# Performance work log

Hardware: AMD Instinct MI355X
Metric: run time of the kernel (lower is better)

## Reference

```python
import math
import jax
import jax.numpy as jnp
from jax import lax
import numpy as np

D_MODEL = 1024
BATCH = 8
SEQ = 2048
DEPTH = 2

GRID_W = 64
CTX_LEN = 256
N_BRANCH = 4
D_BRANCH = D_MODEL // N_BRANCH
S5_GROUP = 16
S5_GROUPS = D_BRANCH // S5_GROUP
S5_STATE = 64
HG_HEAD = 64
HG_HEADS = D_BRANCH // HG_HEAD
HG_CHUNK = 16
RET_HEAD = 64
RET_HEADS = D_BRANCH // RET_HEAD
RET_CHUNK = 64
ROPE_BASE = 10000.0
RW_HEAD = 64
RW_HEADS = D_BRANCH // RW_HEAD
RW_LORA = 16
RW_SHIFT_W = 3 * D_BRANCH + 4 * RW_LORA
LN_EPS = 1e-5
RMS_EPS = 1e-6
RW_GN_EPS = 64e-5
DEEPNORM_ALPHA = (2 * DEPTH) ** 0.25
DEEPNORM_BETA = (8 * DEPTH) ** -0.25
IN_WIDTHS = (D_BRANCH, D_BRANCH,
             D_BRANCH, 2 * D_BRANCH, D_BRANCH, D_BRANCH,
             D_BRANCH, D_BRANCH, D_BRANCH, D_BRANCH,
             RW_SHIFT_W, D_BRANCH,
             N_BRANCH * D_MODEL)
D_IN = sum(IN_WIDTHS)


def layer_norm(x):
    xf = x.astype(jnp.float32)
    mu = xf.mean(-1, keepdims=True)
    var = jnp.square(xf - mu).mean(-1, keepdims=True)
    return ((xf - mu) * lax.rsqrt(var + LN_EPS)).astype(x.dtype)


def rms_norm(x):
    xf = x.astype(jnp.float32)
    return xf * lax.rsqrt(jnp.square(xf).mean(-1, keepdims=True) + RMS_EPS)


def split_heads(a, head_dim):
    return a.reshape(*a.shape[:-1], a.shape[-1] // head_dim, head_dim)


def to_dirs(a):
    return jnp.stack([a, jnp.flip(a, axis=1)])


def flip_bwd(a):
    return jnp.stack([a[0], jnp.flip(a[1], axis=1)])


def from_dirs(a):
    return a[0] + jnp.flip(a[1], axis=1)


def _rope_half(x, pos):
    n = x.shape[-1] // 2
    freqs = ROPE_BASE ** (-jnp.arange(n, dtype=jnp.float32) / n)
    ang = pos.astype(jnp.float32)[:, None] * freqs
    cos = jnp.cos(ang)[:, None, :]
    sin = jnp.sin(ang)[:, None, :]
    x1, x2 = x[..., :n], x[..., n:]
    return jnp.concatenate([x1 * cos - x2 * sin, x1 * sin + x2 * cos], axis=-1)


def rotary_2d(x, rows, cols):
    half = x.shape[-1] // 2
    return jnp.concatenate([_rope_half(x[..., :half], rows), _rope_half(x[..., half:], cols)], axis=-1).astype(x.dtype)


def token_shift_centred(x, mu):
    x_prev = jnp.pad(x[:, :-1], ((0, 0), (1, 0), (0, 0)))
    x_next = jnp.pad(x[:, 1:], ((0, 0), (0, 1), (0, 0)))
    return x + mu[0] * (x_prev - x) + mu[1] * (x_next - x)


def _linear_combine(e1, e2):
    a1, b1 = e1
    a2, b2 = e2
    return a1 * a2, a2 * b1 + b2


def s5_mixer(u, lam_re, lam_im, log_dt, b_re, b_im, c_re, c_im, d_skip, h0):
    bsz, t_len, _ = u.shape
    f32 = jnp.float32
    lam = lax.complex(lam_re.astype(f32), lam_im.astype(f32))
    a_bar = jnp.exp(lam * jnp.exp(log_dt.astype(f32))[..., None])
    b_bar = ((a_bar - 1.0) / lam)[..., None] * lax.complex(b_re.astype(f32), b_im.astype(f32))
    ug = to_dirs(u.astype(f32).reshape(bsz, t_len, S5_GROUPS, S5_GROUP)).astype(jnp.complex64)
    bu = jnp.einsum('dgnp,dbtgp->dbtgn', b_bar, ug)
    bu = bu.at[:, :, 0].add(a_bar[:, None] * h0)
    a_seq = jnp.broadcast_to(a_bar[:, None, None], bu.shape)
    _, h = lax.associative_scan(_linear_combine, (a_seq, bu), axis=2)
    c_mat = lax.complex(c_re.astype(f32), c_im.astype(f32))
    y = jnp.einsum('gpn,btgn->btgp', c_mat, from_dirs(h)).real.reshape(bsz, t_len, D_BRANCH)
    return y + d_skip.astype(f32) * u.astype(f32), h[:, :, -1]


def chunk_state_scan(s0, decay, u):
    def step(s, inp):
        dec, uu = inp
        return dec * s + uu, s
    s_last, starts = lax.scan(step, s0, (jnp.moveaxis(decay, 2, 0), jnp.moveaxis(u, 2, 0)))
    return jnp.moveaxis(starts, 0, 2), s_last


def gla_chunkwise(q, k, v, log_f, s0, chunk):
    nd, bsz, t_len, n_h, _ = q.shape
    n = t_len // chunk
    rs = lambda a: a.reshape(nd, bsz, n, chunk, *a.shape[3:])
    q, k, v, log_f = rs(q), rs(k), rs(v), rs(log_f)
    b = jnp.cumsum(log_f, axis=3)
    causal = jnp.tril(jnp.ones((chunk, chunk), dtype=bool))
    diff = b[:, :, :, :, None] - b[:, :, :, None]
    decay = jnp.exp(jnp.where(causal[:, :, None, None], diff, -jnp.inf))
    attn = jnp.einsum('dbntshk,dbnthk,dbnshk->dbntsh', decay, q, k)
    o = jnp.einsum('dbntsh,dbnshv->dbnthv', attn, v)
    b_last = b[:, :, :, -1]
    u = jnp.einsum('dbnshk,dbnshv->dbnhkv', k * jnp.exp(b_last[:, :, :, None] - b), v)
    starts, s_last = chunk_state_scan(s0, jnp.exp(b_last)[..., None], u)
    o = o + jnp.einsum('dbnthk,dbnhkv->dbnthv', q * jnp.exp(b), starts)
    return o.reshape(nd, bsz, t_len, n_h, v.shape[-1]), s_last


def retention_chunkwise(q, k, v, log_gamma, s0):
    nd, bsz, t_len, n_h, _ = q.shape
    L = RET_CHUNK
    n = t_len // L
    rs = lambda a: a.reshape(nd, bsz, n, L, *a.shape[3:])
    q, k, v = rs(q), rs(k), rs(v)
    pos = jnp.arange(L, dtype=jnp.float32)
    rel = pos[:, None] - pos[None, :]
    dmat = jnp.exp(jnp.where((rel >= 0)[None, :, :, None], rel[None, :, :, None] * log_gamma[:, None, None, :], -jnp.inf))
    attn = jnp.einsum('dbnthk,dbnshk->dbntsh', q, k) * dmat[:, None, None]
    o = jnp.einsum('dbntsh,dbnshv->dbnthv', attn, v)
    q_dec = jnp.exp((pos + 1.0)[None, :, None] * log_gamma[:, None, :])
    k_dec = jnp.exp((L - 1.0 - pos)[None, :, None] * log_gamma[:, None, :])
    u = jnp.einsum('dbnshk,dsh,dbnshv->dbnhkv', k, k_dec, v)
    chunk_dec = jnp.broadcast_to(jnp.exp(L * log_gamma)[:, None, None, :, None, None], (nd, 1, n, n_h, 1, 1))
    starts, s_last = chunk_state_scan(s0, chunk_dec, u)
    o = o + jnp.einsum('dbnthk,dth,dbnhkv->dbnthv', q, q_dec, starts)
    return o.reshape(nd, bsz, t_len, n_h, v.shape[-1]), s_last


def _rwkv7_step(s, inp):
    r, w, k, v, kk, a = inp
    sa = jnp.einsum('dbhvk,dbhk->dbhv', s, -kk)
    s = s * w[..., None, :] + sa[..., None] * (kk * a)[..., None, :] + v[..., None] * k[..., None, :]
    return s, jnp.einsum('dbhvk,dbhk->dbhv', s, r)


def rwkv7_mixer(xs, w0, w2, a0, a2, k_k, k_a, r_k, gn_w, gn_b, s0):
    bsz, t_len, _ = xs.shape
    f32 = jnp.float32
    r, k, v, w_lo, a_lo = jnp.split(xs.astype(f32), [D_BRANCH, 2 * D_BRANCH, 3 * D_BRANCH, 3 * D_BRANCH + 2 * RW_LORA], axis=-1)
    w_lo = w_lo.reshape(bsz, t_len, 2, RW_LORA)
    a_lo = a_lo.reshape(bsz, t_len, 2, RW_LORA)
    lw = -jax.nn.softplus(-(w0[:, None, None] + jnp.einsum('btdr,drc->dbtc', jnp.tanh(w_lo), w2))) - 0.5
    decay = jnp.exp(-jnp.exp(lw))
    iclr = jax.nn.sigmoid(a0[:, None, None] + jnp.einsum('btdr,drc->dbtc', a_lo, a2))
    kk = split_heads(k * k_k, RW_HEAD)
    kk = kk / jnp.maximum(jnp.linalg.norm(kk, axis=-1, keepdims=True), 1e-12)
    k_dir = k[None] * (1.0 + (iclr - 1.0) * k_a)
    hs = lambda a: split_heads(a, RW_HEAD)
    seq = (to_dirs(hs(r)), flip_bwd(hs(decay)), flip_bwd(hs(k_dir)), to_dirs(hs(v)), to_dirs(kk), flip_bwd(hs(iclr)))
    s_last, o = lax.scan(_rwkv7_step, s0, tuple(jnp.moveaxis(a, 2, 0) for a in seq))
    o = from_dirs(jnp.moveaxis(o, 0, 2))
    mu = o.mean(-1, keepdims=True)
    var = jnp.square(o - mu).mean(-1, keepdims=True)
    o = ((o - mu) * lax.rsqrt(var + RW_GN_EPS)).reshape(bsz, t_len, D_BRANCH) * gn_w + gn_b
    bonus = (hs(r[None] * k_dir * r_k).sum(-1, keepdims=True) * hs(v)[None]).sum(0)
    return o + bonus.reshape(bsz, t_len, D_BRANCH), s_last


def zero_states(bsz):
    f32 = jnp.float32
    return (jnp.zeros((2, bsz, S5_GROUPS, S5_STATE), jnp.complex64),
            jnp.zeros((2, bsz, HG_HEADS, HG_HEAD, HG_HEAD), f32),
            jnp.zeros((2, bsz, RET_HEADS, RET_HEAD, RET_HEAD), f32),
            jnp.zeros((2, bsz, RW_HEADS, RW_HEAD, RW_HEAD), f32))


def mixer_layer(h, mod, states, grid, lp):
    f32 = jnp.float32
    bsz, t_len, _ = h.shape
    shift, scale, gate = jnp.split(mod, 3, axis=-1)
    u = layer_norm(h) * (1.0 + scale) + shift
    proj = u @ lp['w_in'] + lp['b_in']
    (s5_u, s5_z, hg_q, hg_f, hg_i, hg_z, rt_q, rt_k, rt_v, rt_z, rw_x, rw_z, gate_logits) = jnp.split(
        proj, np.cumsum(IN_WIDTHS)[:-1].tolist(), axis=-1)
    s5_h0, hg_s0, rt_s0, rw_s0 = states

    y, s5_h = s5_mixer(s5_u, lp['s5_lam_re'], lp['s5_lam_im'], lp['s5_log_dt'], lp['s5_b_re'], lp['s5_b_im'],
                       lp['s5_c_re'], lp['s5_c_im'], lp['s5_d'], s5_h0)
    y = jax.nn.gelu(y)
    y_a = y * jax.nn.sigmoid(y @ lp['s5_glu_w'] + lp['s5_glu_b']) * jax.nn.silu(s5_z)

    lb = lp['hg_lb'][:, None, None]
    fgate = lb + (1.0 - lb) * jax.nn.sigmoid(jnp.moveaxis(hg_f.astype(f32).reshape(bsz, t_len, 2, D_BRANCH), 2, 0))
    hh = lambda a: split_heads(a, HG_HEAD)
    o, hg_s = gla_chunkwise(to_dirs(hh(jax.nn.silu(hg_q))), flip_bwd(hh(1.0 - fgate)), to_dirs(hh(hg_i)),
                            flip_bwd(hh(jnp.log(fgate))), hg_s0, HG_CHUNK)
    y_b = rms_norm(from_dirs(o)).reshape(bsz, t_len, D_BRANCH) * lp['hg_norm_w'] * jax.nn.silu(hg_z)

    q = split_heads(rt_q, RET_HEAD)
    k = split_heads(rt_k, RET_HEAD) * RET_HEAD ** -0.5
    if grid is not None:
        q = rotary_2d(q, grid[0], grid[1])
        k = rotary_2d(k, grid[0], grid[1])
    log_gamma = -jnp.exp(lp['ret_decay'].astype(f32))
    o, rt_s = retention_chunkwise(to_dirs(q), to_dirs(k), to_dirs(split_heads(rt_v, RET_HEAD)), log_gamma, rt_s0)
    y_c = rms_norm(from_dirs(o)).reshape(bsz, t_len, D_BRANCH) * jax.nn.silu(rt_z)

    y_d, rw_s = rwkv7_mixer(token_shift_centred(rw_x, lp['rw_mu']), lp['rw_w0'], lp['rw_w2'], lp['rw_a0'],
                            lp['rw_a2'], lp['rw_kk'], lp['rw_ka'], lp['rw_rk'], lp['rw_gn_w'], lp['rw_gn_b'], rw_s0)
    y_d = y_d * jax.nn.silu(rw_z)

# ... rest of the reference not shown
```

## Files before the change

### kernel.hip

```cpp
#include <hip/hip_runtime.h>
#include <hip/hip_bf16.h>
#include <hip/hip_cooperative_groups.h>
#include <cstdio>
namespace cg = cooperative_groups;

typedef __attribute__((ext_vector_type(8))) short bf16x8;
typedef __attribute__((ext_vector_type(4))) float f32x4;
typedef unsigned short u16;

#define D_ 1024
#define NBATCH 8
#define TT 2304
#define MROWS 18432
#define PC 3904
#define DIN 8000
#define C_S5U 0
#define C_S5Z 256
#define C_HGQ 512
#define C_HGF 768
#define C_HGI 1280
#define C_HGZ 1536
#define C_RTQ 1792
#define C_RTK 2048
#define C_RTV 2304
// ... 51 lines not shown
  x += dppf<0x122>(x);
  x += dppf<0x121>(x);
  return x;
}
__device__ __forceinline__ float wavesum(float x) {
  x = allsum16(x);
  x += __shfl_xor(x, 16, 64);
  x += __shfl_xor(x, 32, 64);
  return x;
}
__device__ __forceinline__ void ld4bf(const u16* p, float (&o)[4]) {
  uint2 v = *(const uint2*)p;
  o[0] = __uint_as_float(v.x << 16); o[1] = __uint_as_float(v.x & 0xffff0000u);
  o[2] = __uint_as_float(v.y << 16); o[3] = __uint_as_float(v.y & 0xffff0000u);
}
__device__ __forceinline__ void st4bf(u16* p, float a, float b, float c, float d) {
  uint2 v; v.x = pack2(a, b); v.y = pack2(c, d);
  *(uint2*)p = v;
}
__device__ __forceinline__ int jmap(int d, int s) { return d == 0 ? s : (s < 256 ? 255 - s : 2559 - s); }
__device__ __forceinline__ bool has_prev(int j) { return j != 0 && j != 256; }
__device__ __forceinline__ bool has_next(int j) { return j != 255 && j != 2303; }

__device__ __forceinline__ const float* hin_ptr(const Params& p, int layer, int row) {
  int b = row / TT, j = row - b * TT;
  if (layer == 0) return j < 256 ? p.in[2] + ((size_t)(b * 256 + j)) * D_ : p.in[0] + ((size_t)(b * 2048 + j - 256)) * D_;
  return j < 256 ? (const float*)(p.ws + OFF_HCTX) + ((size_t)(b * 256 + j)) * D_ : p.out + ((size_t)(b * 2048 + j - 256)) * D_;
}
__device__ __forceinline__ float* hout_ptr(const Params& p, int row) {
  int b = row / TT, j = row - b * TT;
  return j < 256 ? (float*)(p.ws + OFF_HCTX) + ((size_t)(b * 256 + j)) * D_ : p.out + ((size_t)(b * 2048 + j - 256)) * D_;
}
__device__ __forceinline__ int modrow_of(int row) { int b = row / TT, j = row - b * TT; return j < 256 ? 8 : b; }

__device__ void transpose_tile(const float* __restrict__ src, u16* __restrict__ dst, int K, int N, int k0, int n0, float* lds) {
  const int t = tid_();
  __syncthreads();
#pragma unroll
  for (int i = 0; i < 16; i++) {
    int r = i * 4 + (t >> 6), c = t & 63;
    lds[r * 65 + c] = src[(size_t)(k0 + r) * N + n0 + c];
  }
  __syncthreads();
#pragma unroll
  for (int i = 0; i < 16; i++) {
    int r = i * 4 + (t >> 6), c = t & 63;
    dst[(size_t)(n0 + r) * K + k0 + c] = f2bf(lds[c * 65 + r]);
  }
}
__device__ void convert_task(const Params& p, int layer, int task, float* lds) {
  if (task < 2000) {
    int kt = task / 125, nt = task % 125;
    transpose_tile(p.in[6] + (size_t)layer * 1024 * DIN, (u16*)(p.ws + OFF_WINT), 1024, DIN, kt * 64, nt * 64, lds);
  } else if (task < 2256) {
    int q = task - 2000; int br = q >> 6; q &= 63; int kt = q >> 4, nt = q & 15;
    transpose_tile(p.in[31] + ((size_t)layer * 4 + br) * 256 * 1024, (u16*)(p.ws + OFF_WBT) + (size_t)br * 1024 * 256, 256, 1024, kt * 64, nt * 64, lds);
  } else if (task < 2512) {
    int q = task - 2256; int kt = q >> 4, nt = q & 15;
    transpose_tile(p.in[32] + (size_t)layer * 1024 * 1024, (u16*)(p.ws + OFF_WOT), 1024, 1024, kt * 64, nt * 64, lds);
  } else {
    int q = task - 2512; int kt = q >> 2, nt = q & 3;
    transpose_tile(p.in[16] + (size_t)layer * 256 * 256, (u16*)(p.ws + OFF_GLUT), 256, 256, kt * 64, nt * 64, lds);
  }
}
#define N_CONVERT_TASKS 2528

__device__ void mods_task(const Params& p, int task, float* lds) {
  const int t = tid_();
  int layer = task / 48, cgp = task % 48;
  float* sc = lds;
  float* red = lds + 9 * 1024;
  __syncthreads();
  for (int i = t; i < 9 * 1024; i += 256) {
    int r = i >> 10, k = i & 1023;
    float v = r < 8 ? p.in[1][r * 1024 + k] : p.in[3][k];
    sc[i] = siluf_(v);
  }
  __syncthreads();
  int col = cgp * 64 + (t & 63), kq = t >> 6;
  float acc[9];
#pragma unroll
  for (int r = 0; r < 9; r++) acc[r] = 0.f;
  const float* wp = p.in[4] + (size_t)layer * 1024 * 3072 + col;
#pragma unroll 4
  for (int k = kq * 256; k < kq * 256 + 256; k++) {
    float w = wp[(size_t)k * 3072];
#pragma unroll
    for (int r = 0; r < 9; r++) acc[r] += sc[r * 1024 + k] * w;
  }
#pragma unroll
  for (int r = 0; r < 9; r++) red[(kq * 9 + r) * 64 + (t & 63)] = acc[r];
  __syncthreads();
  float* mods = (float*)(p.ws + OFF_MODS);
  for (int i = t; i < 9 * 64; i += 256) {
    int r = i >> 6, c = i & 63;
    float s = red[(0 * 9 + r) * 64 + c] + red[(1 * 9 + r) * 64 + c] + red[(2 * 9 + r) * 64 + c] + red[(3 * 9 + r) * 64 + c];
    int cc = cgp * 64 + c;
    mods[((size_t)layer * 9 + r) * 3072 + cc] = s + p.in[5][layer * 3072 + cc];
  }
}

__device__ void ln_row(const Params& p, int mode, int layer, int row) {
  const int lane = tid_() & 63;
  float v[16];
  if (mode == 0) {
    const float* src = hin_ptr(p, 0, row);
#pragma unroll
    for (int i = 0; i < 4; i++) { float4 q = *(const float4*)(src + i * 256 + lane * 4); v[i*4]=q.x; v[i*4+1]=q.y; v[i*4+2]=q.z; v[i*4+3]=q.w; }
  } else {
    float* src = hout_ptr(p, row);
#pragma unroll
    for (int i = 0; i < 4; i++) { float4 q = *(const float4*)(src + i * 256 + lane * 4); v[i*4]=q.x; v[i*4+1]=q.y; v[i*4+2]=q.z; v[i*4+3]=q.w; }
    float s = 0.f;
#pragma unroll
    for (int i = 0; i < 16; i++) s += v[i];
    float mean = wavesum(s) * (1.f / 1024.f);
    float q2 = 0.f;
#pragma unroll
    for (int i = 0; i < 16; i++) { v[i] -= mean; q2 += v[i] * v[i]; }
    float rstd = rsqrtf(wavesum(q2) * (1.f / 1024.f) + 1e-5f);
    const float* lw = p.in[34] + layer * 1024; const float* lb = p.in[35] + layer * 1024;
#pragma unroll
    for (int i = 0; i < 4; i++) {
      float4 w4 = *(const float4*)(lw + i * 256 + lane * 4), b4 = *(const float4*)(lb + i * 256 + lane * 4);
      v[i*4] = v[i*4] * rstd * w4.x + b4.x; v[i*4+1] = v[i*4+1] * rstd * w4.y + b4.y;
      v[i*4+2] = v[i*4+2] * rstd * w4.z + b4.z; v[i*4+3] = v[i*4+3] * rstd * w4.w + b4.w;
      *(float4*)(src + i * 256 + lane * 4) = make_float4(v[i*4], v[i*4+1], v[i*4+2], v[i*4+3]);
    }
    if (layer == 1) return;
  }
  int ml = mode == 0 ? 0 : 1;
  float s = 0.f;
#pragma unroll
  for (int i = 0; i < 16; i++) s += v[i];
  float mean = wavesum(s) * (1.f / 1024.f);
  float q2 = 0.f;
#pragma unroll
  for (int i = 0; i < 16; i++) { v[i] -= mean; q2 += v[i] * v[i]; }
  float rstd = rsqrtf(wavesum(q2) * (1.f / 1024.f) + 1e-5f);
  const float* md = (const float*)(p.ws + OFF_MODS) + ((size_t)ml * 9 + modrow_of(row)) * 3072;
  u16* up = (u16*)(p.ws + OFF_U) + (size_t)row * 1024;
#pragma unroll
  for (int i = 0; i < 4; i++) {
    float4 sh = *(const float4*)(md + i * 256 + lane * 4), sc = *(const float4*)(md + 1024 + i * 256 + lane * 4);
    st4bf(up + i * 256 + lane * 4, v[i*4] * rstd * (1.f + sc.x) + sh.x, v[i*4+1] * rstd * (1.f + sc.y) + sh.y,
          v[i*4+2] * rstd * (1.f + sc.z) + sh.z, v[i*4+3] * rstd * (1.f + sc.w) + sh.w);
  }
}

#define STAGE_LOAD(P, kk_) do { const unsigned k_ = (kk_); \
  P##a0 = *(const uint4*)(A + (oa + k_)); P##a1 = *(const uint4*)(A + (oa + sa + k_)); \
  P##a2 = *(const uint4*)(A + (oa + 2 * sa + k_)); P##a3 = *(const uint4*)(A + (oa + 3 * sa + k_)); \
  P##b0 = *(const uint4*)(B + (ob + k_)); P##b1 = *(const uint4*)(B + (ob + sb + k_)); \
  if (NT == 4) { P##b2 = *(const uint4*)(B + (ob + 2 * sb + k_)); P##b3 = *(const uint4*)(B + (ob + 3 * sb + k_)); } } while (0)
#define STAGE_WRITE(P, Asw, Bsw) do { \
  *(uint4*)(Asw) = P##a0; *(uint4*)((Asw) + 32 * 72) = P##a1; *(uint4*)((Asw) + 64 * 72) = P##a2; *(uint4*)((Asw) + 96 * 72) = P##a3; \
  *(uint4*)(Bsw) = P##b0; *(uint4*)((Bsw) + 32 * 72) = P##b1; \
  if (NT == 4) { *(uint4*)((Bsw) + 64 * 72) = P##b2; *(uint4*)((Bsw) + 96 * 72) = P##b3; } } while (0)
template <int MT, int NT>
__device__ __forceinline__ void stage_compute(f32x4 (&acc)[MT][NT], const u16* As, const u16* Bs, int lane, int wm, int wn) {
#pragma unroll
  for (int kk = 0; kk < 2; kk++) {
    bf16x8 af[MT], bfr[NT];
#pragma unroll
    for (int mt = 0; mt < MT; mt++) af[mt] = *(const bf16x8*)(As + (wm * MT * 16 + mt * 16 + (lane & 15)) * 72 + kk * 32 + (lane >> 4) * 8);
#pragma unroll
    for (int nt = 0; nt < NT; nt++) bfr[nt] = *(const bf16x8*)(Bs + (wn * NT * 16 + nt * 16 + (lane & 15)) * 72 + kk * 32 + (lane >> 4) * 8);
// ... 69 lines not shown
  const float* bias = p.in[7] + (size_t)layer * DIN;
  u16* proj = (u16*)(p.ws + OFF_PROJ);
#pragma unroll
  for (int nt = 0; nt < 4; nt++) {
    int col = n0 + wn * 64 + nt * 16 + (lane & 15);
    if (col < PC) {
      float bv = bias[col];
#pragma unroll
      for (int mt = 0; mt < 4; mt++)
#pragma unroll
        for (int r = 0; r < 4; r++) {
          int row = m0 + wm * 64 + mt * 16 + (lane >> 4) * 4 + r;
          proj[(size_t)row * PC + col] = f2bf(acc[mt][nt][r] + bv);
        }
    }
  }
}
__device__ void glu_tile(const Params& p, int layer, int latonly, int tm, int tn, u16* lds) {
  int m0 = tile_m0(latonly, tm), n0 = tn * 128;
  f32x4 acc[4][4]; zero_acc(acc);
  u16* proj = (u16*)(p.ws + OFF_PROJ);
  gemm_kloop<4, 4>(acc, proj + (size_t)m0 * PC + C_S5U, PC, (const u16*)(p.ws + OFF_GLUT) + (size_t)n0 * 256, 256, 256, lds);
  const int lane = tid_() & 63, w = tid_() >> 6, wm = w >> 1, wn = w & 1;
  const float* bias = p.in[17] + layer * 256;
#pragma unroll
  for (int nt = 0; nt < 4; nt++) {
    int col = n0 + wn * 64 + nt * 16 + (lane & 15);
    float bv = bias[col];
#pragma unroll
    for (int mt = 0; mt < 4; mt++)
#pragma unroll
      for (int r = 0; r < 4; r++) {
        int row = m0 + wm * 64 + mt * 16 + (lane >> 4) * 4 + r;
        float y = bf2f(proj[(size_t)row * PC + C_S5U + col]);
        float z = bf2f(proj[(size_t)row * PC + C_S5Z + col]);
        proj[(size_t)row * PC + C_S5Z + col] = f2bf(y * sigmoidf_(acc[mt][nt][r] + bv) * siluf_(z));
      }
  }
}
__device__ void merge_tile(const Params& p, int layer, int latonly, int tm, int tn, u16* lds) {
  int m0 = tile_m0(latonly, tm), n0 = tn * 64;
  f32x4 accm[4][2]; zero_acc(accm);
  const u16* proj = (const u16*)(p.ws + OFF_PROJ);
  const int lane = tid_() & 63, w = tid_() >> 6, wm = w >> 1, wn = w & 1;
  const float* bias = p.in[7] + (size_t)layer * DIN + PC;
#pragma unroll 1
  for (int k = 0; k < 4; k++) {
    const int ycol = k == 0 ? C_S5Z : (k == 1 ? C_HGQ : (k == 2 ? C_RTQ : C_RWZ));
    f32x4 accb[4][2]; zero_acc(accb);
    gemm_kloop<4, 2>(accb, proj + (size_t)m0 * PC + ycol, PC,
                     (const u16*)(p.ws + OFF_WBT) + ((size_t)k * 1024 + n0) * 256, 256, 256, lds);
    f32x4 accg[4][2]; zero_acc(accg);
    gemm_kloop<4, 2>(accg, (const u16*)(p.ws + OFF_U) + (size_t)m0 * 1024, 1024,
                     (const u16*)(p.ws + OFF_WINT) + ((size_t)PC + k * 1024 + n0) * 1024, 1024, 1024, lds);
#pragma unroll
    for (int nt = 0; nt < 2; nt++) {
      float bv = bias[k * 1024 + n0 + wn * 32 + nt * 16 + (lane & 15)];
#pragma unroll
      for (int mt = 0; mt < 4; mt++)
#pragma unroll
        for (int r = 0; r < 4; r++) accm[mt][nt][r] += sigmoidf_(accg[mt][nt][r] + bv) * accb[mt][nt][r];
    }
  }
  u16* mg = (u16*)(p.ws + OFF_SCR);
#pragma unroll
  for (int nt = 0; nt < 2; nt++) {
    int col = n0 + wn * 32 + nt * 16 + (lane & 15);
#pragma unroll
    for (int mt = 0; mt < 4; mt++)
#pragma unroll
      for (int r = 0; r < 4; r++) {
        int row = m0 + wm * 64 + mt * 16 + (lane >> 4) * 4 + r;
        mg[(size_t)row * 1024 + col] = f2bf(accm[mt][nt][r]);
      }
  }
}
__device__ void outproj_tile(const Params& p, int layer, int latonly, int tm, int tn, u16* lds) {
  int m0 = tile_m0(latonly, tm), n0 = tn * 128;
  f32x4 acc[4][4]; zero_acc(acc);
  gemm_kloop<4, 4>(acc, (const u16*)(p.ws + OFF_SCR) + (size_t)m0 * 1024, 1024,
                   (const u16*)(p.ws + OFF_WOT) + (size_t)n0 * 1024, 1024, 1024, lds);
  const int lane = tid_() & 63, w = tid_() >> 6, wm = w >> 1, wn = w & 1;
  const float* bias = p.in[33] + layer * 1024;
  const float* mods = (const float*)(p.ws + OFF_MODS) + (size_t)layer * 9 * 3072;
#pragma unroll
  for (int mt = 0; mt < 4; mt++)
#pragma unroll
    for (int r = 0; r < 4; r++) {
      int row = m0 + wm * 64 + mt * 16 + (lane >> 4) * 4 + r;
      const float* hi = hin_ptr(p, layer, row);
      float* ho = hout_ptr(p, row);
      const float* gate = mods + (size_t)modrow_of(row) * 3072 + 2048;
#pragma unroll
      for (int nt = 0; nt < 4; nt++) {
        int col = n0 + wn * 64 + nt * 16 + (lane & 15);
        ho[col] = 1.4142135623730951f * hi[col] + gate[col] * (acc[mt][nt][r] + bias[col]);
      }
    }
}

__device__ void rwkv_scan_task(const Params& p, int layer, int task, float* lds) {
  const int t = tid_();
  const int rq = task & 3, h = (task >> 2) & 3, b = (task >> 4) & 7, d = task >> 7;
  float* sh_lora = lds;
  float* sh_w2 = sh_lora + 512;
  float* sh_a2 = sh_w2 + 1024;
  float* sh_r = sh_a2 + 1024;
  float* sh_w = sh_r + 1024;
  float* sh_k = sh_w + 1024;
  float* sh_kk = sh_k + 1024;
  float* sh_b = sh_kk + 1024;
  float* sh_v = sh_b + 1024;
  float* sh_o = sh_v + 256;
  const u16* proj = (const u16*)(p.ws + OFF_PROJ);
  u16* rwo = (u16*)(p.ws + OFF_RWO) + (size_t)d * MROWS * 256;
  float* bonus = (float*)(p.ws + OFF_BONUS) + (size_t)d * MROWS * 4;
  const float* mu0 = p.in[21] + (size_t)layer * 2 * 832;
  const float* mu1 = mu0 + 832;
  __syncthreads();
  for (int i = t; i < 1024; i += 256) {
    int rr = i >> 6, c = i & 63;
    sh_w2[i] = p.in[23][(((size_t)layer * 2 + d) * 16 + rr) * 256 + h * 64 + c];
    sh_a2[i] = p.in[25][(((size_t)layer * 2 + d) * 16 + rr) * 256 + h * 64 + c];
  }
  const int pst = t >> 4, cq = t & 15;
  const int ch0 = h * 64 + cq * 4;
  float mur0[4], mur1[4], muk0[4], muk1[4], w0v[4], a0v[4], kkw[4], kaw[4], rkw[4];
#pragma unroll
  for (int i = 0; i < 4; i++) {
    mur0[i] = mu0[ch0 + i]; mur1[i] = mu1[ch0 + i];
    muk0[i] = mu0[256 + ch0 + i]; muk1[i] = mu1[256 + ch0 + i];
    w0v[i] = p.in[22][((size_t)layer * 2 + d) * 256 + ch0 + i];
    a0v[i] = p.in[24][((size_t)layer * 2 + d) * 256 + ch0 + i];
    kkw[i] = p.in[26][layer * 256 + ch0 + i];
    kaw[i] = p.in[27][layer * 256 + ch0 + i];
    rkw[i] = p.in[28][layer * 256 + ch0 + i];
  }
  const int vch = 512 + h * 64 + rq * 16 + cq;
  const float muv0 = mu0[vch], muv1 = mu1[vch];
  const int lidx0 = t * 2;
  float lmu00, lmu01, lmu10, lmu11;
  {
    int q = lidx0 & 31;
    int col = q < 16 ? (768 + d * 16 + q) : (800 + d * 16 + (q - 16));
    lmu00 = mu0[col]; lmu01 = mu0[col + 1]; lmu10 = mu1[col]; lmu11 = mu1[col + 1];
  }
  const int rl = t >> 4, ks = t & 15;
  float4 S = make_float4(0.f, 0.f, 0.f, 0.f);
  unsigned lx0 = 0, lx1 = 0, lxp0 = 0, lxp1 = 0, lxn0 = 0, lxn1 = 0;
  uint2 rr_c, rr_p, rr_n, rk_c, rk_p, rk_n;
  unsigned rv_c, rv_p, rv_n;
  auto fetch = [&](int s0) {
    {
      int st2 = lidx0 >> 5, q = lidx0 & 31;
      int j = jmap(d, s0 + st2);
      int col = q < 16 ? (768 + d * 16 + q) : (800 + d * 16 + (q - 16));
      const u16* pr = proj + ((size_t)(b * TT + j)) * PC + C_RWX + col;
      const u16* prp = has_prev(j) ? pr - PC : pr;
      const u16* prn = has_next(j) ? pr + PC : pr;
      lx0 = pr[0]; lx1 = pr[1]; lxp0 = prp[0]; lxp1 = prp[1]; lxn0 = prn[0]; lxn1 = prn[1];
    }
    int j = jmap(d, s0 + pst);
    const u16* pr = proj + ((size_t)(b * TT + j)) * PC + C_RWX;
    const u16* prp = has_prev(j) ? pr - PC : pr;
    const u16* prn = has_next(j) ? pr + PC : pr;
    rr_c = *(const uint2*)(pr + ch0); rr_p = *(const uint2*)(prp + ch0); rr_n = *(const uint2*)(prn + ch0);
    rk_c = *(const uint2*)(pr + 256 + ch0); rk_p = *(const uint2*)(prp + 256 + ch0); rk_n = *(const uint2*)(prn + 256 + ch0);
    rv_c = pr[vch]; rv_p = prp[vch]; rv_n = prn[vch];
  };
  auto unpack4 = [](uint2 v, float (&o)[4]) {
    o[0] = __uint_as_float(v.x << 16); o[1] = __uint_as_float(v.x & 0xffff0000u);
    o[2] = __uint_as_float(v.y << 16); o[3] = __uint_as_float(v.y & 0xffff0000u);
  };
  fetch(0);
  for (int s0 = 0; s0 < TT; s0 += 16) {
    {
      int st2 = lidx0 >> 5, q = lidx0 & 31;
      int ja = jmap(d, s0 + st2);
      const float hpa = has_prev(ja) ? 1.f : 0.f, hna = has_next(ja) ? 1.f : 0.f;
      float x0 = __uint_as_float(lx0 << 16), x1 = __uint_as_float(lx1 << 16);
      float xs0 = x0 + lmu00 * (__uint_as_float(lxp0 << 16) * hpa - x0) + lmu10 * (__uint_as_float(lxn0 << 16) * hna - x0);
      float xs1 = x1 + lmu01 * (__uint_as_float(lxp1 << 16) * hpa - x1) + lmu11 * (__uint_as_float(lxn1 << 16) * hna - x1);
      if (q < 16) { xs0 = tanhf(xs0); xs1 = tanhf(xs1); }
      *(float2*)(sh_lora + lidx0) = make_float2(xs0, xs1);
    }
    __syncthreads();
    const int jcur = jmap(d, s0 + pst);
    {
      const float hpf = has_prev(jcur) ? 1.f : 0.f, hnf = has_next(jcur) ? 1.f : 0.f;
      float r4[4], k4[4], t0[4], t1[4];
      unpack4(rr_c, r4); unpack4(rr_p, t0); unpack4(rr_n, t1);
#pragma unroll
      for (int i = 0; i < 4; i++) r4[i] = r4[i] + mur0[i] * (t0[i] * hpf - r4[i]) + mur1[i] * (t1[i] * hnf - r4[i]);
      unpack4(rk_c, k4); unpack4(rk_p, t0); unpack4(rk_n, t1);
#pragma unroll
      for (int i = 0; i < 4; i++) k4[i] = k4[i] + muk0[i] * (t0[i] * hpf - k4[i]) + muk1[i] * (t1[i] * hnf - k4[i]);
      float wl[4], al[4];
#pragma unroll
      for (int i = 0; i < 4; i++) { wl[i] = w0v[i]; al[i] = a0v[i]; }
#pragma unroll
      for (int rr = 0; rr < 16; rr++) {
        float lw_ = sh_lora[pst * 32 + rr], la_ = sh_lora[pst * 32 + 16 + rr];
        float4 w2 = *(const float4*)(sh_w2 + rr * 64 + cq * 4);
        float4 a2 = *(const float4*)(sh_a2 + rr * 64 + cq * 4);
        wl[0] += lw_ * w2.x; wl[1] += lw_ * w2.y; wl[2] += lw_ * w2.z; wl[3] += lw_ * w2.w;
        al[0] += la_ * a2.x; al[1] += la_ * a2.y; al[2] += la_ * a2.z; al[3] += la_ * a2.w;
      }
      float wv[4], kd[4], kk[4], bb[4];
      float ss = 0.f, bon = 0.f;
#pragma unroll
      for (int i = 0; i < 4; i++) {
        float a = wl[i];
        float lw = fminf(a, 0.f) - __logf(1.f + __expf(-fabsf(a))) - 0.5f;
        wv[i] = __expf(-__expf(lw));
        float ic = sigmoidf_(al[i]);
        float kr = k4[i] * kkw[i];
        kk[i] = kr; ss += kr * kr;
        kd[i] = k4[i] * (1.f + (ic - 1.f) * kaw[i]);
        bb[i] = ic;
        bon += r4[i] * kd[i] * rkw[i];
      }
      ss = allsum16(ss); bon = allsum16(bon);
      float inv = 1.f / fmaxf(sqrtf(ss), 1e-12f);
#pragma unroll
      for (int i = 0; i < 4; i++) { kk[i] *= inv; bb[i] *= kk[i]; }
      *(float4*)(sh_r + pst * 64 + cq * 4) = make_float4(r4[0], r4[1], r4[2], r4[3]);
      *(float4*)(sh_w + pst * 64 + cq * 4) = make_float4(wv[0], wv[1], wv[2], wv[3]);
      *(float4*)(sh_k + pst * 64 + cq * 4) = make_float4(kd[0], kd[1], kd[2], kd[3]);
      *(float4*)(sh_kk + pst * 64 + cq * 4) = make_float4(kk[0], kk[1], kk[2], kk[3]);
      *(float4*)(sh_b + pst * 64 + cq * 4) = make_float4(bb[0], bb[1], bb[2], bb[3]);
      if (rq == 0 && cq == 0) bonus[(size_t)(b * TT + jcur) * 4 + h] = bon;
      float xv = __uint_as_float(rv_c << 16);
      sh_v[pst * 16 + cq] = xv + muv0 * (__uint_as_float(rv_p << 16) * hpf - xv) + muv1 * (__uint_as_float(rv_n << 16) * hnf - xv);
    }
    __syncthreads();
    if (s0 + 16 < TT) fetch(s0 + 16);
    float oacc = 0.f;
    {
      float4 nkk = *(const float4*)(sh_kk + ks * 4), nw = *(const float4*)(sh_w + ks * 4), nb4 = *(const float4*)(sh_b + ks * 4);
      float4 nk = *(const float4*)(sh_k + ks * 4), nr = *(const float4*)(sh_r + ks * 4);
      float nv = sh_v[rl];
#pragma unroll 2
      for (int st = 0; st < 16; st++) {
        const float4 kk4 = nkk, w4 = nw, b4 = nb4, k4 = nk, r4 = nr; const float vv = nv;
        {
          const int sn = (st + 1) & 15;
          nkk = *(const float4*)(sh_kk + sn * 64 + ks * 4); nw = *(const float4*)(sh_w + sn * 64 + ks * 4);
          nb4 = *(const float4*)(sh_b + sn * 64 + ks * 4); nk = *(const float4*)(sh_k + sn * 64 + ks * 4);
          nr = *(const float4*)(sh_r + sn * 64 + ks * 4); nv = sh_v[sn * 16 + rl];
        }
        float sa = -((S.x * kk4.x + S.y * kk4.y) + (S.z * kk4.z + S.w * kk4.w));
        sa = allsum16(sa);
        S.x = S.x * w4.x + (sa * b4.x + vv * k4.x);
        S.y = S.y * w4.y + (sa * b4.y + vv * k4.y);
        S.z = S.z * w4.z + (sa * b4.z + vv * k4.z);
        S.w = S.w * w4.w + (sa * b4.w + vv * k4.w);
        float o = (S.x * r4.x + S.y * r4.y) + (S.z * r4.z + S.w * r4.w);
        o = allsum16(o);
        oacc = (ks == st) ? o : oacc;
      }
    }
    sh_o[ks * 16 + rl] = oacc;
    __syncthreads();
    rwo[(size_t)(b * TT + jcur) * 256 + h * 64 + rq * 16 + cq] = f2bf(sh_o[pst * 16 + cq]);
  }
}

__device__ void rwkv_combine_row(const Params& p, int layer, int row) {
  const int lane = tid_() & 63, h = tid_() >> 6;
  const int ch = h * 64 + lane;
  int b = row / TT, j = row - b * TT;
  const u16* rwo = (const u16*)(p.ws + OFF_RWO);
  float o = bf2f(rwo[(size_t)row * 256 + ch]) + bf2f(rwo[(size_t)MROWS * 256 + (size_t)row * 256 + ch]);
  float mean = wavesum(o) * (1.f / 64.f);
  float dlt = o - mean;
  float var = wavesum(dlt * dlt) * (1.f / 64.f);
  float on = dlt * rsqrtf(var + 64e-5f) * p.in[29][layer * 256 + ch] + p.in[30][layer * 256 + ch];
  u16* proj = (u16*)(p.ws + OFF_PROJ);
  u16* pr = proj + (size_t)row * PC;
  const float* mu0 = p.in[21] + (size_t)layer * 2 * 832; const float* mu1 = mu0 + 832;
  int vc = C_RWX + 512 + ch;
  float xv = bf2f(pr[vc]);
  float xvp = has_prev(j) ? bf2f(pr[vc - PC]) : 0.f;
  float xvn = has_next(j) ? bf2f(pr[vc + PC]) : 0.f;
  float v = xv + mu0[512 + ch] * (xvp - xv) + mu1[512 + ch] * (xvn - xv);
  const float* bonus = (const float*)(p.ws + OFF_BONUS);
  float bs = bonus[(size_t)row * 4 + h] + bonus[(size_t)MROWS * 4 + (size_t)row * 4 + h];
  float z = bf2f(pr[C_RWZ + ch]);
  pr[C_RWZ + ch] = f2bf((on + bs * v) * siluf_(z));
}

template <int MX, int PASS>
__device__ __forceinline__ void gla_sweep(const Params& p, int layer, int d, int b, int h, int c, float* lds) {
  const int t = tid_(), w = t >> 6, lane = t & 63;
  float* kbuf = lds;
  float* fbuf = kbuf + 1024;
  float* qbuf = fbuf + 1024;
  float* vbuf = qbuf + 1024;
  float* part = vbuf + 1024;
  u16* proj = (u16*)(p.ws + OFF_PROJ);
  const int dbh = (d * 8 + b) * 4 + h;
  float* stt = (float*)(p.ws + (MX == 0 ? OFF_HGST : OFF_RTST)) + ((size_t)dbh * 9 + c) * 4096;
  float S[16];
#pragma unroll
  for (int i = 0; i < 16; i++) S[i] = PASS == 1 ? 0.f : stt[(w * 16 + i) * 64 + lane];
  float gam = 1.f;
  if (MX == 1) gam = __expf(-__expf(p.in[20][((size_t)layer * 2 + d) * 4 + h]));
  float Pl = 1.f;
  const int pst = t >> 4, c4 = (t & 15) * 4;
  float lb4[4] = {0.f, 0.f, 0.f, 0.f};
  if (MX == 0 && layer == 1) {
#pragma unroll
    for (int i = 0; i < 4; i++) {
      float l0 = p.in[18][(0 * 2 + d) * 256 + h * 64 + c4 + i], l1 = p.in[18][(1 * 2 + d) * 256 + h * 64 + c4 + i];
      float mx = fmaxf(l0, l1);
      float e0 = __expf(l0 - mx), e1 = __expf(l1 - mx);
      lb4[i] = e1 / (e0 + e1);
    }
  }
  const int vcol0 = (MX == 0 ? C_HGI : C_RTV) + h * 64;
  const float* rope = (const float*)(p.ws + OFF_ROPE);
  uint2 r_a, r_b, r_c, r_d, r_v; float4 r_cs0, r_cs1;
  r_a = r_b = r_c = r_d = r_v = make_uint2(0u, 0u); r_cs0 = r_cs1 = make_float4(1.f, 0.f, 1.f, 0.f);
  auto fetch = [&](int s0) {
    int j = jmap(d, s0 + pst);
    const u16* pr = proj + (size_t)(b * TT + j) * PC;
    r_v = *(const uint2*)(pr + vcol0 + c4);
    if (MX == 0) {
      r_a = *(const uint2*)(pr + C_HGF + d * 256 + h * 64 + c4);
      if (PASS == 2) r_b = *(const uint2*)(pr + C_HGQ + h * 64 + c4);
    } else {
      r_a = *(const uint2*)(pr + C_RTK + h * 64 + c4);
      r_c = *(const uint2*)(pr + C_RTK + h * 64 + (c4 ^ 16));
      if (PASS == 2) { r_b = *(const uint2*)(pr + C_RTQ + h * 64 + c4); r_d = *(const uint2*)(pr + C_RTQ + h * 64 + (c4 ^ 16)); }
      if (j >= 256) {
        int tl = j - 256;
        int pos = (c4 & 32) ? (tl & 63) : (tl >> 6);
        const float* rp = rope + (pos * 16 + (c4 & 15)) * 2;
        r_cs0 = *(const float4*)rp; r_cs1 = *(const float4*)(rp + 4);
      } else { r_cs0 = make_float4(1.f, 0.f, 1.f, 0.f); r_cs1 = r_cs0; }
    }
  };
  auto unpack4 = [](uint2 v, float (&o)[4]) {
    o[0] = __uint_as_float(v.x << 16); o[1] = __uint_as_float(v.x & 0xffff0000u);
    o[2] = __uint_as_float(v.y << 16); o[3] = __uint_as_float(v.y & 0xffff0000u);
  };
  u16* ofp; int ofs;
// ... 189 lines not shown
#pragma unroll
        for (int i4 = 0; i4 < 4; i4++) {
          float4 uu = *(const float4*)(ubuf + st * 16 + i4 * 4);
          bur += bbr[i4*4] * uu.x + bbr[i4*4+1] * uu.y + bbr[i4*4+2] * uu.z + bbr[i4*4+3] * uu.w;
          bui += bbi[i4*4] * uu.x + bbi[i4*4+1] * uu.y + bbi[i4*4+2] * uu.z + bbi[i4*4+3] * uu.w;
        }
        float nre = are * hre - aim * him + bur;
        float nim = are * him + aim * hre + bui;
        hre = nre; him = nim;
        if (PASS == 2) *(unsigned*)(hbuf + st * 136 + lane * 2) = pack2(hre, him);
      }
      if (PASS == 2) {
        __syncthreads();
        f32x4 acc = (f32x4){0.f, 0.f, 0.f, 0.f};
#pragma unroll
        for (int ks = 0; ks < 4; ks++) {
          bf16x8 af = *(const bf16x8*)(hbuf + (lane & 15) * 136 + ks * 32 + (lane >> 4) * 8);
          acc = __builtin_amdgcn_mfma_f32_16x16x32_bf16(af, cfrag[ks], acc, 0, 0, 0);
        }
#pragma unroll
        for (int r = 0; r < 4; r++) {
          int st = (lane >> 4) * 4 + r;
          int jl = d == 0 ? sub * 16 + st : 63 - (sub * 16 + st);
          float* yp = ybuf + jl * 16 + (lane & 15);
          if (d == 0) *yp = acc[r]; else *yp += acc[r];
        }
      }
    }
    if (PASS == 1) st5[sidx] = make_float2(hre, him);
  }
  if (PASS == 2) {
    __syncthreads();
    const float* dsk = p.in[15] + layer * 256 + g * 16;
#pragma unroll
    for (int i = 0; i < 16; i++) {
      int idx = lane + 64 * i; int jl = idx >> 4, pp = idx & 15;
      u16* up = proj + (size_t)(b * TT + nc * 64 + jl) * PC + C_S5U + g * 16 + pp;
      float y = ybuf[jl * 16 + pp] + dsk[pp] * bf2f(*up);
      *up = f2bf(geluf_(y));
    }
  }
}
__device__ void s5_carry_task(const Params& p, int layer, int task) {
  int e = task * 256 + tid_();
  int n = e & 63, g = (e >> 6) & 15, d = e >> 13;
  float lre = p.in[8][(((size_t)layer * 2 + d) * 16 + g) * 64 + n];
  float lim = p.in[9][(((size_t)layer * 2 + d) * 16 + g) * 64 + n];
  float dt = __expf(p.in[10][((size_t)layer * 2 + d) * 16 + g]);
  float mag = __expf(lre * dt * 64.f);
  float sn, cs; sincosf(lim * dt * 64.f, &sn, &cs);
  float are = mag * cs, aim = mag * sn;
  float2* st5 = (float2*)(p.ws + OFF_S5ST) + (size_t)(e >> 6) * 36 * 64 + n;
  float sre = 0.f, sim = 0.f;
  for (int c = 0; c < 36; c++) {
    float2 E = st5[(size_t)c * 64];
    st5[(size_t)c * 64] = make_float2(sre, sim);
    float nre = are * sre - aim * sim + E.x;
    float nim = are * sim + aim * sre + E.y;
    sre = nre; sim = nim;
  }
}

__device__ __forceinline__ void group_barrier(unsigned* cnt, unsigned target) {
  __syncthreads();
  if (tid_() == 0) {
    __threadfence();
    __hip_atomic_fetch_add(cnt, 1u, __ATOMIC_RELAXED, __HIP_MEMORY_SCOPE_AGENT);
    while (__hip_atomic_load(cnt, __ATOMIC_RELAXED, __HIP_MEMORY_SCOPE_AGENT) < target) __builtin_amdgcn_s_sleep(2);
    __threadfence();
  }
  __syncthreads();
}
#define LDS_FLOATS 18432
#define SYNC() grid.sync()

__global__ void __launch_bounds__(256, 2) fwd_megakernel(Params p) {
  cg::grid_group grid = cg::this_grid();
  __shared__ __attribute__((aligned(16))) float lds[LDS_FLOATS];
  const int bid = blockIdx.x, nb = gridDim.x, t = tid_();

  for (int task = bid; task < N_CONVERT_TASKS + 96 + 1; task += nb) {
    if (task < 96) mods_task(p, task, lds);
    else if (task == 96) {
      if (t == 0) *(unsigned*)(p.ws + OFF_BAR) = 0u;
      float* rope = (float*)(p.ws + OFF_ROPE);
      for (int i = t; i < 1024; i += 256) {
        int pos = i >> 4, fi = i & 15;
        float fr = powf(10000.f, -(float)fi / 16.f);
        float ang = (float)pos * fr;
        rope[i * 2] = cosf(ang); rope[i * 2 + 1] = sinf(ang);
      }
    } else convert_task(p, 0, task - 97, lds);
  }
  SYNC();
  for (int task = bid; task < MROWS / 4; task += nb) ln_row(p, 0, 0, task * 4 + (t >> 6));
  SYNC();

  for (int layer = 0; layer < 2; layer++) {
    const int latonly = layer;
    if ((nb & 7) == 0) { int tm, tn; for (int it = 0; xcd_tile(it, bid, nb, 144, 31, 6, tm, tn); it++) inproj_tile(p, layer, tm, tn, (u16*)lds); }
    else for (int task = bid; task < 144 * 31; task += nb) inproj_tile(p, layer, task / 31, task % 31, (u16*)lds);
    SYNC();
    {
      const int ncg = latonly ? 8 : 9, ncs = latonly ? 32 : 36;
      const int NG = 64 * ncg, NS = 32 * ncs;
      auto p2_task = [&](int task) {
        if (task < NG) {
          int nc = task % ncg + (latonly ? 1 : 0); int q = task / ncg; int h = q & 3; q >>= 2; int b = q & 7; int mx = q >> 3;
          gla_p2_task(p, layer, mx, b, h, nc, lds);
        } else {
          int q = task - NG; int gq = q & 3; q >>= 2; int nc = q % ncs + (latonly ? 4 : 0); int b = q / ncs;
          s5_task<2>(p, layer, ((b * 36 + nc) << 2) | gq, lds);
        }
      };
      if (nb >= 384) {
        if (bid < 256) rwkv_scan_task(p, layer, bid, lds);
        else {
          const int gb = bid - 256, ng = nb - 256;
          unsigned* bar = (unsigned*)(p.ws + OFF_BAR);
          for (int task = gb; task < 2304; task += ng) {
            if (task < 1152) gla_p1_task(p, layer, task, lds); else s5_task<1>(p, layer, task - 1152, lds);
          }
          group_barrier(bar, (unsigned)ng * (2u * layer + 1u));
          for (int task = gb; task < 2048 + 64; task += ng) {
            if (task < 2048) gla_carry_task(p, layer, task); else s5_carry_task(p, layer, task - 2048);
          }
          group_barrier(bar, (unsigned)ng * (2u * layer + 2u));
          for (int task = gb; task < NG + NS; task += ng) p2_task(task);
        }
        SYNC();
      } else {
        for (int task = bid; task < 256 + 2304; task += nb) {
          if (task < 256) rwkv_scan_task(p, layer, task, lds);
          else if (task < 256 + 1152) gla_p1_task(p, layer, task - 256, lds);
          else s5_task<1>(p, layer, task - 256 - 1152, lds);
        }
        SYNC();
        for (int task = bid; task < 2048 + 64; task += nb) {
          if (task < 2048) gla_carry_task(p, layer, task); else s5_carry_task(p, layer, task - 2048);
        }
        SYNC();
        for (int task = bid; task < NG + NS; task += nb) p2_task(task);
        SYNC();
      }
    }
    {
      const int ntm = latonly ? 128 : 144;
      for (int task = bid; task < ntm * 2 + MROWS; task += nb) {
        if (task < ntm * 2) glu_tile(p, layer, latonly, task >> 1, task & 1, (u16*)lds);
        else {
          int row = task - ntm * 2;
          if (!(latonly && (row % TT) < 256)) rwkv_combine_row(p, layer, row);
        }
      }
    }
    SYNC();
    {
      const int ntm = latonly ? 128 : 144;
      if ((nb & 7) == 0) { int tm, tn; for (int it = 0; xcd_tile(it, bid, nb, ntm, 16, 8, tm, tn); it++) merge_tile(p, layer, latonly, tm, tn, (u16*)lds); }
      else for (int task = bid; task < ntm * 16; task += nb) merge_tile(p, layer, latonly, task >> 4, task & 15, (u16*)lds);
    }
    SYNC();
    {
      const int ntm = latonly ? 128 : 144;
      if ((nb & 7) == 0) { int tm, tn; for (int it = 0; xcd_tile(it, bid, nb, ntm, 8, 8, tm, tn); it++) outproj_tile(p, layer, latonly, tm, tn, (u16*)lds); }
      else for (int task = bid; task < ntm * 8; task += nb) outproj_tile(p, layer, latonly, task >> 3, task & 7, (u16*)lds);
    }
    SYNC();
    if (layer == 0) {
      for (int task = bid; task < MROWS / 4 + N_CONVERT_TASKS; task += nb) {
        if (task < N_CONVERT_TASKS) convert_task(p, 1, task, lds);
        else ln_row(p, 1, 0, (task - N_CONVERT_TASKS) * 4 + (t >> 6));
      }
      SYNC();
    } else {
      for (int task = bid; task < NBATCH * 2048 / 4; task += nb) {
        int r = task * 4 + (t >> 6); int b = r >> 11, tl = r & 2047;
        ln_row(p, 1, 1, b * TT + 256 + tl);
      }
    }
  }
}

extern "C" void kernel_launch(void* const* d_in, const int* in_sizes, int n_in,
                              void* d_out, int out_size, void* d_ws, size_t ws_size,
                              hipStream_t stream) {
  static int grid_blocks = 0;
  if (!grid_blocks) {
    int dev = 0, cus = 0, per_cu = 0;
    (void)hipGetDevice(&dev);
    (void)hipDeviceGetAttribute(&cus, hipDeviceAttributeMultiprocessorCount, dev);
    (void)hipOccupancyMaxActiveBlocksPerMultiprocessor(&per_cu, fwd_megakernel, 256, 0);
    if (per_cu > 2) per_cu = 2;
    if (per_cu < 1) per_cu = 1;
    grid_blocks = cus * per_cu;
  }
  if (ws_size < WS_NEED) { fprintf(stderr, "workspace too small\n"); return; }
  Params p{};
  for (int i = 0; i < 36; i++) p.in[i] = (const float*)d_in[i];
  p.out = (float*)d_out;
  p.ws = (char*)d_ws;
  void* args[] = {&p};
  hipError_t e = hipLaunchCooperativeKernel((void*)fwd_megakernel, dim3(grid_blocks), dim3(256), args, 0, stream);
  if (e != hipSuccess) fprintf(stderr, "cooperative launch failed: %s (grid %d)\n", hipGetErrorString(e), grid_blocks);
}
```

Before: 4.664 ms.

## Halve RWKV scan blocks, add dynamic p2 work queue, hoist outproj epilogue loads

Each RWKV scan block now carries two value-row states (32 value channels instead of 16), so the scan needs 128 blocks instead of 256. The freed blocks join the GLA/S5 group, and once finished the RWKV blocks pull phase-2 tasks from an atomic work counter shared by all blocks, replacing static striding. The outproj epilogue hoists gate and bias loads and the row pointers out of the per-row loop, and the mods loop unroll rises to 16. This adds register pressure in the scan and atomic contention on the queue counter.

```diff
diff --git a/kernel.hip b/kernel.hip
--- a/kernel.hip
+++ b/kernel.hip
@@ -157,7 +157,7 @@
 #pragma unroll
   for (int r = 0; r < 9; r++) acc[r] = 0.f;
   const float* wp = p.in[4] + (size_t)layer * 1024 * 3072 + col;
-#pragma unroll 4
+#pragma unroll 16
   for (int k = kq * 256; k < kq * 256 + 256; k++) {
     float w = wp[(size_t)k * 3072];
 #pragma unroll
@@ -393,26 +393,28 @@
                    (const u16*)(p.ws + OFF_WOT) + (size_t)n0 * 1024, 1024, 1024, lds);
   const int lane = tid_() & 63, w = tid_() >> 6, wm = w >> 1, wn = w & 1;
   const float* bias = p.in[33] + layer * 1024;
-  const float* mods = (const float*)(p.ws + OFF_MODS) + (size_t)layer * 9 * 3072;
+  const float* hi0 = hin_ptr(p, layer, m0);
+  float* ho0 = hout_ptr(p, m0);
+  const float* gate = (const float*)(p.ws + OFF_MODS) + ((size_t)layer * 9 + modrow_of(m0)) * 3072 + 2048;
+  float gv[4], bv[4];
+#pragma unroll
+  for (int nt = 0; nt < 4; nt++) { int col = n0 + wn * 64 + nt * 16 + (lane & 15); gv[nt] = gate[col]; bv[nt] = bias[col]; }
 #pragma unroll
   for (int mt = 0; mt < 4; mt++)
 #pragma unroll
     for (int r = 0; r < 4; r++) {
-      int row = m0 + wm * 64 + mt * 16 + (lane >> 4) * 4 + r;
-      const float* hi = hin_ptr(p, layer, row);
-      float* ho = hout_ptr(p, row);
-      const float* gate = mods + (size_t)modrow_of(row) * 3072 + 2048;
+      const int rloc = wm * 64 + mt * 16 + (lane >> 4) * 4 + r;
 #pragma unroll
       for (int nt = 0; nt < 4; nt++) {
-        int col = n0 + wn * 64 + nt * 16 + (lane & 15);
-        ho[col] = 1.4142135623730951f * hi[col] + gate[col] * (acc[mt][nt][r] + bias[col]);
+        const int col = n0 + wn * 64 + nt * 16 + (lane & 15);
+        ho0[rloc * 1024 + col] = 1.4142135623730951f * hi0[rloc * 1024 + col] + gv[nt] * (acc[mt][nt][r] + bv[nt]);
       }
     }
 }
 
 __device__ void rwkv_scan_task(const Params& p, int layer, int task, float* lds) {
   const int t = tid_();
-  const int rq = task & 3, h = (task >> 2) & 3, b = (task >> 4) & 7, d = task >> 7;
+  const int rh = task & 1, h = (task >> 1) & 3, b = (task >> 3) & 7, d = task >> 6;
   float* sh_lora = lds;
   float* sh_w2 = sh_lora + 512;
   float* sh_a2 = sh_w2 + 1024;
@@ -422,7 +424,7 @@
   float* sh_kk = sh_k + 1024;
   float* sh_b = sh_kk + 1024;
   float* sh_v = sh_b + 1024;
-  float* sh_o = sh_v + 256;
+  float* sh_o = sh_v + 512;
   const u16* proj = (const u16*)(p.ws + OFF_PROJ);
   u16* rwo = (u16*)(p.ws + OFF_RWO) + (size_t)d * MROWS * 256;
   float* bonus = (float*)(p.ws + OFF_BONUS) + (size_t)d * MROWS * 4;
@@ -447,8 +449,8 @@
     kaw[i] = p.in[27][layer * 256 + ch0 + i];
     rkw[i] = p.in[28][layer * 256 + ch0 + i];
   }
-  const int vch = 512 + h * 64 + rq * 16 + cq;
-  const float muv0 = mu0[vch], muv1 = mu1[vch];
+  const int vch = 512 + h * 64 + rh * 32 + cq;
+  const float muv0 = mu0[vch], muv1 = mu1[vch], muw0 = mu0[vch + 16], muw1 = mu1[vch + 16];
   const int lidx0 = t * 2;
   float lmu00, lmu01, lmu10, lmu11;
   {
@@ -457,10 +459,10 @@
     lmu00 = mu0[col]; lmu01 = mu0[col + 1]; lmu10 = mu1[col]; lmu11 = mu1[col + 1];
   }
   const int rl = t >> 4, ks = t & 15;
-  float4 S = make_float4(0.f, 0.f, 0.f, 0.f);
+  float4 S = make_float4(0.f, 0.f, 0.f, 0.f), S2 = make_float4(0.f, 0.f, 0.f, 0.f);
   unsigned lx0 = 0, lx1 = 0, lxp0 = 0, lxp1 = 0, lxn0 = 0, lxn1 = 0;
   uint2 rr_c, rr_p, rr_n, rk_c, rk_p, rk_n;
-  unsigned rv_c, rv_p, rv_n;
+  unsigned rv_c, rv_p, rv_n, rw_c, rw_p, rw_n;
   auto fetch = [&](int s0) {
     {
       int st2 = lidx0 >> 5, q = lidx0 & 31;
@@ -478,6 +480,7 @@
     rr_c = *(const uint2*)(pr + ch0); rr_p = *(const uint2*)(prp + ch0); rr_n = *(const uint2*)(prn + ch0);
     rk_c = *(const uint2*)(pr + 256 + ch0); rk_p = *(const uint2*)(prp + 256 + ch0); rk_n = *(const uint2*)(prn + 256 + ch0);
     rv_c = pr[vch]; rv_p = prp[vch]; rv_n = prn[vch];
+    rw_c = pr[vch + 16]; rw_p = prp[vch + 16]; rw_n = prn[vch + 16];
   };
   auto unpack4 = [](uint2 v, float (&o)[4]) {
     o[0] = __uint_as_float(v.x << 16); o[1] = __uint_as_float(v.x & 0xffff0000u);
@@ -540,40 +543,54 @@
       *(float4*)(sh_k + pst * 64 + cq * 4) = make_float4(kd[0], kd[1], kd[2], kd[3]);
       *(float4*)(sh_kk + pst * 64 + cq * 4) = make_float4(kk[0], kk[1], kk[2], kk[3]);
       *(float4*)(sh_b + pst * 64 + cq * 4) = make_float4(bb[0], bb[1], bb[2], bb[3]);
-      if (rq == 0 && cq == 0) bonus[(size_t)(b * TT + jcur) * 4 + h] = bon;
+      if (rh == 0 && cq == 0) bonus[(size_t)(b * TT + jcur) * 4 + h] = bon;
       float xv = __uint_as_float(rv_c << 16);
-      sh_v[pst * 16 + cq] = xv + muv0 * (__uint_as_float(rv_p << 16) * hpf - xv) + muv1 * (__uint_as_float(rv_n << 16) * hnf - xv);
+      sh_v[pst * 32 + cq] = xv + muv0 * (__uint_as_float(rv_p << 16) * hpf - xv) + muv1 * (__uint_as_float(rv_n << 16) * hnf - xv);
+      float xw = __uint_as_float(rw_c << 16);
+      sh_v[pst * 32 + 16 + cq] = xw + muw0 * (__uint_as_float(rw_p << 16) * hpf - xw) + muw1 * (__uint_as_float(rw_n << 16) * hnf - xw);
     }
     __syncthreads();
     if (s0 + 16 < TT) fetch(s0 + 16);
-    float oacc = 0.f;
+    float oacc = 0.f, oacc2 = 0.f;
     {
       float4 nkk = *(const float4*)(sh_kk + ks * 4), nw = *(const float4*)(sh_w + ks * 4), nb4 = *(const float4*)(sh_b + ks * 4);
       float4 nk = *(const float4*)(sh_k + ks * 4), nr = *(const float4*)(sh_r + ks * 4);
-      float nv = sh_v[rl];
+      float nv = sh_v[rl], nv2 = sh_v[16 + rl];
 #pragma unroll 2
       for (int st = 0; st < 16; st++) {
-        const float4 kk4 = nkk, w4 = nw, b4 = nb4, k4 = nk, r4 = nr; const float vv = nv;
+        const float4 kk4 = nkk, w4 = nw, b4 = nb4, k4 = nk, r4 = nr; const float vv = nv, vv2 = nv2;
         {
           const int sn = (st + 1) & 15;
           nkk = *(const float4*)(sh_kk + sn * 64 + ks * 4); nw = *(const float4*)(sh_w + sn * 64 + ks * 4);
           nb4 = *(const float4*)(sh_b + sn * 64 + ks * 4); nk = *(const float4*)(sh_k + sn * 64 + ks * 4);
-          nr = *(const float4*)(sh_r + sn * 64 + ks * 4); nv = sh_v[sn * 16 + rl];
+          nr = *(const float4*)(sh_r + sn * 64 + ks * 4); nv = sh_v[sn * 32 + rl]; nv2 = sh_v[sn * 32 + 16 + rl];
         }
         float sa = -((S.x * kk4.x + S.y * kk4.y) + (S.z * kk4.z + S.w * kk4.w));
-        sa = allsum16(sa);
+        float sa2 = -((S2.x * kk4.x + S2.y * kk4.y) + (S2.z * kk4.z + S2.w * kk4.w));
+        sa = allsum16(sa); sa2 = allsum16(sa2);
         S.x = S.x * w4.x + (sa * b4.x + vv * k4.x);
         S.y = S.y * w4.y + (sa * b4.y + vv * k4.y);
         S.z = S.z * w4.z + (sa * b4.z + vv * k4.z);
         S.w = S.w * w4.w + (sa * b4.w + vv * k4.w);
+        S2.x = S2.x * w4.x + (sa2 * b4.x + vv2 * k4.x);
+        S2.y = S2.y * w4.y + (sa2 * b4.y + vv2 * k4.y);
+        S2.z = S2.z * w4.z + (sa2 * b4.z + vv2 * k4.z);
+        S2.w = S2.w * w4.w + (sa2 * b4.w + vv2 * k4.w);
         float o = (S.x * r4.x + S.y * r4.y) + (S.z * r4.z + S.w * r4.w);
-        o = allsum16(o);
+        float o2 = (S2.x * r4.x + S2.y * r4.y) + (S2.z * r4.z + S2.w * r4.w);
+        o = allsum16(o); o2 = allsum16(o2);
         oacc = (ks == st) ? o : oacc;
-      }
-    }
-    sh_o[ks * 16 + rl] = oacc;
+        oacc2 = (ks == st) ? o2 : oacc2;
+      }
+    }
+    sh_o[ks * 32 + rl] = oacc;
+    sh_o[ks * 32 + 16 + rl] = oacc2;
     __syncthreads();
-    rwo[(size_t)(b * TT + jcur) * 256 + h * 64 + rq * 16 + cq] = f2bf(sh_o[pst * 16 + cq]);
+    {
+      u16* op = rwo + (size_t)(b * TT + jcur) * 256 + h * 64 + rh * 32 + cq;
+      op[0] = f2bf(sh_o[pst * 32 + cq]);
+      op[16] = f2bf(sh_o[pst * 32 + 16 + cq]);
+    }
   }
 }
 
@@ -929,7 +946,7 @@
   for (int task = bid; task < N_CONVERT_TASKS + 96 + 1; task += nb) {
     if (task < 96) mods_task(p, task, lds);
     else if (task == 96) {
-      if (t == 0) *(unsigned*)(p.ws + OFF_BAR) = 0u;
+      if (t < 4) ((unsigned*)(p.ws + OFF_BAR))[t] = 0u;
       float* rope = (float*)(p.ws + OFF_ROPE);
       for (int i = t; i < 1024; i += 256) {
         int pos = i >> 4, fi = i & 15;
@@ -960,11 +977,18 @@
           s5_task<2>(p, layer, ((b * 36 + nc) << 2) | gq, lds);
         }
       };
-      if (nb >= 384) {
-        if (bid < 256) rwkv_scan_task(p, layer, bid, lds);
-        else {
-          const int gb = bid - 256, ng = nb - 256;
-          unsigned* bar = (unsigned*)(p.ws + OFF_BAR);
+      if (nb >= 256) {
+        unsigned* bar = (unsigned*)(p.ws + OFF_BAR);
+        const int ng = nb - 128;
+        if (bid < 128) {
+          rwkv_scan_task(p, layer, bid, lds);
+          if (t == 0) {
+            while (__hip_atomic_load(bar, __ATOMIC_RELAXED, __HIP_MEMORY_SCOPE_AGENT) < (unsigned)ng * (2u * layer + 2u)) __builtin_amdgcn_s_sleep(8);
+            __threadfence();
+          }
+          __syncthreads();
+        } else {
+          const int gb = bid - 128;
           for (int task = gb; task < 2304; task += ng) {
             if (task < 1152) gla_p1_task(p, layer, task, lds); else s5_task<1>(p, layer, task - 1152, lds);
           }
@@ -973,14 +997,22 @@
             if (task < 2048) gla_carry_task(p, layer, task); else s5_carry_task(p, layer, task - 2048);
           }
           group_barrier(bar, (unsigned)ng * (2u * layer + 2u));
-          for (int task = gb; task < NG + NS; task += ng) p2_task(task);
+        }
+        int* shq = (int*)(lds + LDS_FLOATS - 4);
+        for (;;) {
+          __syncthreads();
+          if (t == 0) *shq = (int)__hip_atomic_fetch_add(bar + 1 + layer, 1u, __ATOMIC_RELAXED, __HIP_MEMORY_SCOPE_AGENT);
+          __syncthreads();
+          const int task = *shq;
+          if (task >= NG + NS) break;
+          p2_task(task);
         }
         SYNC();
       } else {
-        for (int task = bid; task < 256 + 2304; task += nb) {
-          if (task < 256) rwkv_scan_task(p, layer, task, lds);
-          else if (task < 256 + 1152) gla_p1_task(p, layer, task - 256, lds);
-          else s5_task<1>(p, layer, task - 256 - 1152, lds);
+        for (int task = bid; task < 128 + 2304; task += nb) {
+          if (task < 128) rwkv_scan_task(p, layer, task, lds);
+          else if (task < 128 + 1152) gla_p1_task(p, layer, task - 128, lds);
+          else s5_task<1>(p, layer, task - 128 - 1152, lds);
         }
         SYNC();
         for (int task = bid; task < 2048 + 64; task += nb) {
```

Result: faster. 4.355 ms (-6.6%).
